# Kernel tuning notes

Measured on AMD Instinct MI355X. Metric: run time of the kernel, lower is better.

Reference implementation:

```python
"""Hybrid streaming-encoder trunk: DEPTH layers of a macaron hybrid block.

Each layer (pre-RMSNorm, plain residual adds):
  x = x + 1/2 * SwiGLU_1(RMSNorm(x))
  h = RMSNorm(x); z = h @ w_in   (single combined projection, columns partitioned)
     head group A (16 channel blocks, width 1024): Griffin recurrent branch
        gelu(gate) * RG-LRU(causal depthwise conv4(x_branch))
     head group B (8 heads x 128, width 1024): chunked attention, chunk 64,
        each chunk attends to itself + previous 8 chunks (gathered 9-chunk band),
        learned per-head relative-position bias on clipped distance
     y = concat(RMSNorm_A(yA), RMSNorm_B(yB)) @ w_out ; x = x + y
  x = x + 1/2 * SwiGLU_2(RMSNorm(x))
Final RMSNorm.

Input x: (BATCH, SEQ, D_MODEL) float32. Output: (BATCH, SEQ, D_MODEL).
Per-layer parameters are stacked along a leading DEPTH axis.
"""
import jax, jax.numpy as jnp
from jax import lax
import numpy as np

D_MODEL = 2048
BATCH = 16
SEQ = 2048
DEPTH = 2

CHUNK = 64
LEFT_CHUNKS = 8
BAND_CHUNKS = LEFT_CHUNKS + 1
D_MIX = D_MODEL
D_LRU = D_MIX // 2
LRU_HEADS = 16
LRU_BLOCK = D_LRU // LRU_HEADS
CONV_WIDTH = 4
LRU_C = 8.0
D_ATT = D_MIX - D_LRU
ATT_HEADS = 8
HEAD_DIM = D_ATT // ATT_HEADS
MAX_REL = 128
N_REL = 2 * MAX_REL + 1
D_FF = 5632
D_IN = 2 * D_LRU + 3 * D_ATT
EPS = 1e-6
NEG_INF = -1e30


def rmsnorm(x, g):
    xf = x.astype(jnp.float32)
    y = xf * lax.rsqrt(jnp.mean(xf * xf, axis=-1, keepdims=True) + EPS)
    return (y * g.astype(jnp.float32)).astype(x.dtype)


def swiglu(h, w_gate, w_up, w_down):
    return (jax.nn.silu(h @ w_gate) * (h @ w_up)) @ w_down


def causal_dwconv(x, w, b):
    s = x.shape[1]
    xp = jnp.pad(x, ((0, 0), (CONV_WIDTH - 1, 0), (0, 0)))
    y = b
    for k in range(CONV_WIDTH):
        y = y + xp[:, k:k + s] * w[k]
    return y


def block_diag_linear(x, w, b):
    bsz, s, _ = x.shape
    xh = x.reshape(bsz, s, LRU_HEADS, LRU_BLOCK)
    return jnp.einsum('bshi,hij->bshj', xh, w).reshape(bsz, s, D_LRU) + b


def _lin_rec_combine(e1, e2):
    a1, b1 = e1
    a2, b2 = e2
    return a1 * a2, a2 * b1 + b2


def rg_lru(x, w_a, b_a, w_x, b_x, lam):
    r = jax.nn.sigmoid(block_diag_linear(x, w_a, b_a)).astype(jnp.float32)
    i = jax.nn.sigmoid(block_diag_linear(x, w_x, b_x)).astype(jnp.float32)
    log_a = -LRU_C * r * jax.nn.softplus(-lam.astype(jnp.float32))
    a = jnp.exp(log_a)
    mult = jnp.sqrt(-jnp.expm1(2.0 * log_a))
    u = mult * i * x.astype(jnp.float32)
    _, h = lax.associative_scan(_lin_rec_combine, (a, u), axis=1)
    return h.astype(x.dtype)


def chunk_attention(q, k, v, rel_table):
    bsz, s, _ = q.shape
    nc = s // CHUNK
    q = q.reshape(bsz, nc, CHUNK, ATT_HEADS, HEAD_DIM)
    k = k.reshape(bsz, nc, CHUNK, ATT_HEADS, HEAD_DIM)
    v = v.reshape(bsz, nc, CHUNK, ATT_HEADS, HEAD_DIM)
    pad = ((0, 0), (LEFT_CHUNKS, 0), (0, 0), (0, 0), (0, 0))
    kp = jnp.pad(k, pad)
    vp = jnp.pad(v, pad)
    band_idx = np.arange(nc)[:, None] + np.arange(BAND_CHUNKS)[None, :]
    nk = BAND_CHUNKS * CHUNK
    kb = kp[:, band_idx].reshape(bsz, nc, nk, ATT_HEADS, HEAD_DIM)
    vb = vp[:, band_idx].reshape(bsz, nc, nk, ATT_HEADS, HEAD_DIM)
    scores = jnp.einsum('bcqhd,bckhd->bhcqk', q, kb).astype(jnp.float32) * (HEAD_DIM ** -0.5)
    key_off = (np.arange(BAND_CHUNKS)[:, None] * CHUNK - LEFT_CHUNKS * CHUNK
               + np.arange(CHUNK)[None, :]).reshape(-1)
    rel = key_off[None, :] - np.arange(CHUNK)[:, None]
    rel_idx = np.clip(rel, -MAX_REL, MAX_REL) + MAX_REL
    bias = rel_table[:, rel_idx].astype(jnp.float32)
    valid = (np.arange(nc)[:, None] - LEFT_CHUNKS + np.arange(BAND_CHUNKS)[None, :]) >= 0
    valid = np.repeat(valid, CHUNK, axis=1)
    scores = scores + bias[None, :, None]
    scores = jnp.where(valid[None, None, :, None, :], scores, NEG_INF)
    p = jax.nn.softmax(scores, axis=-1).astype(v.dtype)
    o = jnp.einsum('bhcqk,bckhd->bcqhd', p, vb)
    return o.reshape(bsz, s, D_ATT)


def setup_inputs(seed: int = 0) -> dict:
    key = jax.random.key(seed)
    ks = jax.random.split(key, 24)
    f32 = jnp.float32

    def nrm(k, shape, fan_in):
        return jax.random.normal(k, shape, f32) * (fan_in ** -0.5)

    def gain(k, shape):
        return 1.0 + 0.02 * jax.random.normal(k, shape, f32)

    u = jax.random.uniform(ks[13], (DEPTH, D_LRU), f32, 0.9, 0.999)
    sig = u ** (1.0 / LRU_C)
    lam = jnp.log(sig) - jnp.log1p(-sig)
    return {
        "x": jax.random.normal(ks[0], (BATCH, SEQ, D_MODEL), f32),
        "ffn1_norm": gain(ks[1], (DEPTH, D_MODEL)),
        "ffn1_w_gate": nrm(ks[2], (DEPTH, D_MODEL, D_FF), D_MODEL),
        "ffn1_w_up": nrm(ks[3], (DEPTH, D_MODEL, D_FF), D_MODEL),
        "ffn1_w_down": nrm(ks[4], (DEPTH, D_FF, D_MODEL), D_FF),
        "mix_norm": gain(ks[5], (DEPTH, D_MODEL)),
        "w_in": nrm(ks[6], (DEPTH, D_MODEL, D_IN), D_MODEL),
        "conv_w": nrm(ks[7], (DEPTH, CONV_WIDTH, D_LRU), CONV_WIDTH),
        "conv_b": 0.01 * jax.random.normal(ks[8], (DEPTH, D_LRU), f32),
        "lru_gate_a_w": nrm(ks[9], (DEPTH, LRU_HEADS, LRU_BLOCK, LRU_BLOCK), LRU_BLOCK),
        "lru_gate_a_b": 0.01 * jax.random.normal(ks[10], (DEPTH, D_LRU), f32),
        "lru_gate_x_w": nrm(ks[11], (DEPTH, LRU_HEADS, LRU_BLOCK, LRU_BLOCK), LRU_BLOCK),
        "lru_gate_x_b": 0.01 * jax.random.normal(ks[12], (DEPTH, D_LRU), f32),
        "lru_lambda": lam,
        "rel_bias": 0.1 * jax.random.normal(ks[14], (DEPTH, ATT_HEADS, N_REL), f32),
        "lru_out_norm": gain(ks[15], (DEPTH, D_LRU)),
        "att_out_norm": gain(ks[16], (DEPTH, D_ATT)),
        "w_out": nrm(ks[17], (DEPTH, D_MIX, D_MODEL), D_MIX),
        "ffn2_norm": gain(ks[18], (DEPTH, D_MODEL)),
        "ffn2_w_gate": nrm(ks[19], (DEPTH, D_MODEL, D_FF), D_MODEL),
        "ffn2_w_up": nrm(ks[20], (DEPTH, D_MODEL, D_FF), D_MODEL),
        "ffn2_w_down": nrm(ks[21], (DEPTH, D_FF, D_MODEL), D_FF),
        "final_norm": gain(ks[22], (D_MODEL,)),
    }


def reference(x, ffn1_norm, ffn1_w_gate, ffn1_w_up, ffn1_w_down, mix_norm, w_in,
              conv_w, conv_b, lru_gate_a_w, lru_gate_a_b, lru_gate_x_w, lru_gate_x_b,
              lru_lambda, rel_bias, lru_out_norm, att_out_norm, w_out,
              ffn2_norm, ffn2_w_gate, ffn2_w_up, ffn2_w_down, final_norm):
    splits = [D_LRU, 2 * D_LRU, 2 * D_LRU + D_ATT, 2 * D_LRU + 2 * D_ATT]
    for l in range(DEPTH):
        h = rmsnorm(x, ffn1_norm[l])
        x = x + 0.5 * swiglu(h, ffn1_w_gate[l], ffn1_w_up[l], ffn1_w_down[l])
        h = rmsnorm(x, mix_norm[l])
        z = h @ w_in[l]
        xl, gl, q, k, v = jnp.split(z, splits, axis=-1)
        xl = causal_dwconv(xl, conv_w[l], conv_b[l])
        y_lru = rg_lru(xl, lru_gate_a_w[l], lru_gate_a_b[l], lru_gate_x_w[l],
                       lru_gate_x_b[l], lru_lambda[l]) * jax.nn.gelu(gl)
        y_att = chunk_attention(q, k, v, rel_bias[l])
        y = jnp.concatenate([rmsnorm(y_lru, lru_out_norm[l]),
                             rmsnorm(y_att, att_out_norm[l])], axis=-1)
        x = x + y @ w_out[l]
        h = rmsnorm(x, ffn2_norm[l])
        x = x + 0.5 * swiglu(h, ffn2_w_gate[l], ffn2_w_up[l], ffn2_w_down[l])
    return rmsnorm(x, final_norm)
```

## Files before the change

kernel.hip:

```cpp
#include <hip/hip_runtime.h>
#include <hip/hip_cooperative_groups.h>
#include <cstdio>
#include <cstdint>
namespace cg = cooperative_groups;

#define LAS __attribute__((address_space(3)))
#define LAUNDER(v) asm volatile("" : "+v"(v))
typedef unsigned short bf16_t;
typedef short bf16x8 __attribute__((ext_vector_type(8)));
typedef float f32x4 __attribute__((ext_vector_type(4)));
typedef float f32x2 __attribute__((ext_vector_type(2)));
typedef unsigned u32x4 __attribute__((ext_vector_type(4)));
typedef unsigned u32x2 __attribute__((ext_vector_type(2)));

constexpr int NB = 16, SEQ = 2048, M = NB * SEQ, D = 2048, FF = 5632, DIN = 5120, DL = 1024, NH = 8, HD = 128, NREL = 257, DEPTH = 2;
constexpr int ZLD = 3072;
constexpr float EPS = 1e-6f;
constexpr float LOG2E = 1.4426950408889634f;

constexpr size_t MiB = 1u << 20;
constexpr size_t SZ_WGU = (size_t)2 * FF * D * 2, SZ_WD = (size_t)D * FF * 2, SZ_WIN = (size_t)DIN * D * 2, SZ_WOUT = (size_t)D * D * 2;
constexpr size_t OFF_WGU1 = 0, OFF_WD1 = OFF_WGU1 + SZ_WGU, OFF_WIN = OFF_WD1 + SZ_WD, OFF_WOUT = OFF_WIN + SZ_WIN, OFF_WGU2 = OFF_WOUT + SZ_WOUT, OFF_WD2 = OFF_WGU2 + SZ_WGU;
constexpr size_t LAYER_W = OFF_WD2 + SZ_WD;
static_assert(LAYER_W == 160 * MiB, "weights per layer");
// ... 329 lines not shown
        if constexpr (ALIGN_EPI) { if (wr == 0) PG8_BAR; }
        if constexpr (!Epi::AFTER_DRAIN) { E(acc, cur, wr, wc, fr, fq); S.done(cur); }
        if constexpr (Epi::MIDK) { if (has_next) E.prep(nxt); }
        if (!has_next) break;
#pragma unroll
        for (int a = 0; a < 2; ++a)
#pragma unroll
            for (int b = 0; b < 2; ++b)
#pragma unroll
                for (int m = 0; m < 4; ++m)
#pragma unroll
                    for (int n = 0; n < 2; ++n) acc[a][b][m][n] = (f32x4){0.f, 0.f, 0.f, 0.f};
        cur = nxt; cA = nA; cB = nB; ++ui;
        if constexpr (ALIGN_EPI) { if (wr == 1) PG8_BAR; }
    }
    PG8_WAIT_V(0);
    if constexpr (!ALIGN_EPI) { if (wr == 0) PG8_BAR; }
    PG8_BAR;
#undef PG8_SA
#undef PG8_SB
#undef PG8_STAGE
#undef PG8_LDA
#undef PG8_LDB
#undef PG8_MMA
#undef PG8_WAIT_V
#undef PG8_WAIT_L
#undef PG8_BAR
#undef PG8_SCHED
}
}

#define LDS_WAIT() asm volatile("s_waitcnt lgkmcnt(0)" ::: "memory")

__device__ __forceinline__ float wave_sum(float v) {
#pragma unroll
    for (int o = 1; o < 64; o <<= 1) v += __shfl_xor(v, o);
    return v;
}

__device__ __forceinline__ void p0_transpose_item(const float* W, const float* gain, int K, int N, bf16_t* WT, int ilv, LAS float* scr, int item, int lane, const float* gain2 = nullptr) {
    const int nblk = N / 32, kb = item / nblk, nb = item % nblk, k0 = 64 * kb, n0 = 32 * nb;
#pragma unroll 8
    for (int i = 0; i < 32; ++i) { const int kk = 2 * i + (lane >> 5); scr[kk * 33 + (lane & 31)] = W[(size_t)(k0 + kk) * N + n0 + (lane & 31)]; }
    LDS_WAIT(); asm volatile("" ::: "memory");
    const int c = lane & 7;
    f32x4 g0 = (f32x4){1.f, 1.f, 1.f, 1.f}, g1 = g0;
    if (gain) { const float* gp = (gain2 && k0 >= 1024) ? gain2 + (k0 - 1024) : gain + k0; g0 = *(const f32x4*)(gp + 8 * c); g1 = *(const f32x4*)(gp + 8 * c + 4); }
#pragma unroll
    for (int j = 0; j < 4; ++j) { const int n = (lane >> 3) + 8 * j; const LAS float* s = scr + (8 * c) * 33 + n;
        u32x4 o; o.x = cvt_pk_bf16(s[0 * 33] * g0.x, s[1 * 33] * g0.y); o.y = cvt_pk_bf16(s[2 * 33] * g0.z, s[3 * 33] * g0.w); o.z = cvt_pk_bf16(s[4 * 33] * g1.x, s[5 * 33] * g1.y); o.w = cvt_pk_bf16(s[6 * 33] * g1.z, s[7 * 33] * g1.w);
        const int nn = n0 + n; const int row = ilv < 0 ? nn : ((nn >> 7) * 256 + (nn & 127) + ilv);
        *(u32x4*)(WT + (size_t)row * K + k0 + 8 * c) = o; }
    LDS_WAIT(); asm volatile("" ::: "memory");
}

__device__ __forceinline__ void rms_rows_bf16(const float* x, const float* g, bf16_t* out, int gw, int NGW, int lane) {
    LAUNDER(lane);
    f32x4 gv[8];
#pragma unroll
    for (int j = 0; j < 8; ++j) gv[j] = *(const f32x4*)(g + 4 * lane + 256 * j);
    for (int m = gw; m < M; m += NGW) {
        const f32x4* xr = (const f32x4*)(x + (size_t)m * D) + lane; f32x4 v[8]; float s = 0.f;
#pragma unroll
        for (int j = 0; j < 8; ++j) { v[j] = xr[64 * j]; s += (v[j].x * v[j].x + v[j].y * v[j].y) + (v[j].z * v[j].z + v[j].w * v[j].w); }
        const float rstd = 1.0f / sqrtf(wave_sum(s) * (1.0f / D) + EPS);
        u32x2* o8 = (u32x2*)(out + (size_t)m * D) + lane;
#pragma unroll
        for (int j = 0; j < 8; ++j) { const f32x4 o = v[j] * rstd * gv[j]; u32x2 w; w.x = cvt_pk_bf16(o.x, o.y); w.y = cvt_pk_bf16(o.z, o.w); o8[64 * j] = w; }
    }
}
__device__ __forceinline__ void cast_rows_bf16(const float* x, bf16_t* out, float* ssq, int gw, int NGW, int lane) {
    LAUNDER(lane);
    for (int m = gw; m < M; m += NGW) {
        const f32x4* xr = (const f32x4*)(x + (size_t)m * D) + lane; f32x4 v[8]; float s = 0.f;
#pragma unroll
        for (int j = 0; j < 8; ++j) { v[j] = xr[64 * j]; s += (v[j].x * v[j].x + v[j].y * v[j].y) + (v[j].z * v[j].z + v[j].w * v[j].w); }
        s = wave_sum(s);
        if (lane == 0) { f32x4* pp = (f32x4*)(ssq + (size_t)m * 8); pp[0] = (f32x4){s, 0.f, 0.f, 0.f}; pp[1] = (f32x4){0.f, 0.f, 0.f, 0.f}; }
        u32x2* o8 = (u32x2*)(out + (size_t)m * D) + lane;
#pragma unroll
        for (int j = 0; j < 8; ++j) { u32x2 w; w.x = cvt_pk_bf16(v[j].x, v[j].y); w.y = cvt_pk_bf16(v[j].z, v[j].w); o8[64 * j] = w; }
    }
}
__device__ __forceinline__ void rms_rows_f32_inplace(float* x, const float* g, int gw, int NGW, int lane) {
    LAUNDER(lane);
    f32x4 gv[8];
#pragma unroll
    for (int j = 0; j < 8; ++j) gv[j] = *(const f32x4*)(g + 4 * lane + 256 * j);
    for (int m = gw; m < M; m += NGW) {
        f32x4* xr = (f32x4*)(x + (size_t)m * D) + lane; f32x4 v[8]; float s = 0.f;
#pragma unroll
        for (int j = 0; j < 8; ++j) { v[j] = xr[64 * j]; s += (v[j].x * v[j].x + v[j].y * v[j].y) + (v[j].z * v[j].z + v[j].w * v[j].w); }
        const float rstd = 1.0f / sqrtf(wave_sum(s) * (1.0f / D) + EPS);
#pragma unroll
        for (int j = 0; j < 8; ++j) xr[64 * j] = v[j] * rstd * gv[j];
    }
}
__device__ __forceinline__ void rms_rows_bf16_to_f32(const bf16_t* x, const float* g, float* out, int gw, int NGW, int lane) {
    LAUNDER(lane);
    f32x4 gv[4][2];
#pragma unroll
    for (int j = 0; j < 4; ++j) { const float* gp = g + 512 * j + 8 * lane; gv[j][0] = *(const f32x4*)gp; gv[j][1] = *(const f32x4*)(gp + 4); }
    for (int m = gw; m < M; m += NGW) {
        const u32x4* xr = (const u32x4*)(x + (size_t)m * D) + lane; u32x4 raw[4]; float s = 0.f;
#pragma unroll
        for (int j = 0; j < 4; ++j) raw[j] = xr[64 * j];
        float v[4][8];
#pragma unroll
        for (int j = 0; j < 4; ++j) {
            v[j][0] = bf_lo(raw[j].x); v[j][1] = bf_hi(raw[j].x); v[j][2] = bf_lo(raw[j].y); v[j][3] = bf_hi(raw[j].y);
            v[j][4] = bf_lo(raw[j].z); v[j][5] = bf_hi(raw[j].z); v[j][6] = bf_lo(raw[j].w); v[j][7] = bf_hi(raw[j].w);
#pragma unroll
            for (int e = 0; e < 8; ++e) s += v[j][e] * v[j][e];
        }
        const float rstd = 1.0f / sqrtf(wave_sum(s) * (1.0f / D) + EPS);
        f32x4* orow = (f32x4*)(out + (size_t)m * D + 8 * lane);
#pragma unroll
        for (int j = 0; j < 4; ++j) {
            orow[128 * j] = (f32x4){v[j][0] * rstd * gv[j][0].x, v[j][1] * rstd * gv[j][0].y, v[j][2] * rstd * gv[j][0].z, v[j][3] * rstd * gv[j][0].w};
            orow[128 * j + 1] = (f32x4){v[j][4] * rstd * gv[j][1].x, v[j][5] * rstd * gv[j][1].y, v[j][6] * rstd * gv[j][1].z, v[j][7] * rstd * gv[j][1].w};
        }
    }
}
__device__ __forceinline__ void ynorm_rows(bf16_t* y, const float* g_lru, const float* g_att, int gw, int NGW, int lane) {
    LAUNDER(lane);
    f32x4 gv[4][2];
#pragma unroll
    for (int j = 0; j < 4; ++j) { const float* gp = (j < 2 ? g_lru + 512 * j : g_att + 512 * (j - 2)) + 8 * lane; gv[j][0] = *(const f32x4*)gp; gv[j][1] = *(const f32x4*)(gp + 4); }
    for (int m = gw; m < M; m += NGW) {
        u32x4* yr = (u32x4*)(y + (size_t)m * D) + lane; u32x4 raw[4]; float s0 = 0.f, s1 = 0.f;
#pragma unroll
        for (int j = 0; j < 4; ++j) raw[j] = yr[64 * j];
        float v[4][8];
#pragma unroll
        for (int j = 0; j < 4; ++j) {
            v[j][0] = bf_lo(raw[j].x); v[j][1] = bf_hi(raw[j].x); v[j][2] = bf_lo(raw[j].y); v[j][3] = bf_hi(raw[j].y);
            v[j][4] = bf_lo(raw[j].z); v[j][5] = bf_hi(raw[j].z); v[j][6] = bf_lo(raw[j].w); v[j][7] = bf_hi(raw[j].w);
            float s = 0.f;
#pragma unroll
            for (int e = 0; e < 8; ++e) s += v[j][e] * v[j][e];
            if (j < 2) s0 += s; else s1 += s;
        }
        const float r0 = 1.0f / sqrtf(wave_sum(s0) * (1.0f / 1024.f) + EPS), r1 = 1.0f / sqrtf(wave_sum(s1) * (1.0f / 1024.f) + EPS);
#pragma unroll
        for (int j = 0; j < 4; ++j) { const float r = j < 2 ? r0 : r1; u32x4 w;
            w.x = cvt_pk_bf16(v[j][0] * r * gv[j][0].x, v[j][1] * r * gv[j][0].y); w.y = cvt_pk_bf16(v[j][2] * r * gv[j][0].z, v[j][3] * r * gv[j][0].w);
            w.z = cvt_pk_bf16(v[j][4] * r * gv[j][1].x, v[j][5] * r * gv[j][1].y); w.w = cvt_pk_bf16(v[j][6] * r * gv[j][1].z, v[j][7] * r * gv[j][1].w);
            yr[64 * j] = w; }
    }
}

constexpr int LM_BIAS = 0;
constexpr int LM_CW = 8448;
constexpr int LM_CB = 9472;
constexpr int LM_P = 10240;
constexpr int LM_H = 18432;
__device__ __forceinline__ void lru_unit(LAS unsigned char* lds, const bf16_t* zm, bf16_t* yraw, float* yp, const float* conv_w, const float* conv_b, const float* wa, const float* ba,
                                         const float* wx, const float* bx, const float* lam, int b, int hb, int tid) {
    LAUNDER(tid);
    const int lane = tid & 63, w = tid >> 6, fr = lane & 15, fq = lane >> 4;
    LAS float* cwL = (LAS float*)(lds + LM_CW); LAS float* cbL = (LAS float*)(lds + LM_CB);
    if (tid < 256) cwL[tid] = conv_w[(tid >> 6) * DL + hb * 64 + (tid & 63)];
    else if (tid < 320) cbL[tid - 256] = conv_b[hb * 64 + tid - 256];
    bf16x8 WA[4][2], WX[4][2];
#pragma unroll
    for (int nt = 0; nt < 4; ++nt)
#pragma unroll
        for (int ks = 0; ks < 2; ++ks) {
            const float* pa = wa + ((size_t)hb * 64 + ks * 32 + 8 * fq) * 64 + nt * 16 + fr; const float* px = wx + ((size_t)hb * 64 + ks * 32 + 8 * fq) * 64 + nt * 16 + fr;
            u32x4 ua, ux;
            ua.x = cvt_pk_bf16(pa[0 * 64], pa[1 * 64]); ua.y = cvt_pk_bf16(pa[2 * 64], pa[3 * 64]); ua.z = cvt_pk_bf16(pa[4 * 64], pa[5 * 64]); ua.w = cvt_pk_bf16(pa[6 * 64], pa[7 * 64]);
            ux.x = cvt_pk_bf16(px[0 * 64], px[1 * 64]); ux.y = cvt_pk_bf16(px[2 * 64], px[3 * 64]); ux.z = cvt_pk_bf16(px[4 * 64], px[5 * 64]); ux.w = cvt_pk_bf16(px[6 * 64], px[7 * 64]);
            WA[nt][ks] = __builtin_bit_cast(bf16x8, ua); WX[nt][ks] = __builtin_bit_cast(bf16x8, ux);
        }
    bf16x8 ID[2];
#pragma unroll
    for (int p = 0; p < 2; ++p)
#pragma unroll
        for (int e = 0; e < 8; ++e) ID[p][e] = (8 * fq + e == 16 * p + fr) ? (short)0x3F80 : (short)0;
    float pba[4], pbx[4], pcl[4];
#pragma unroll
    for (int nt = 0; nt < 4; ++nt) { const int c = hb * 64 + nt * 16 + fr; pba[nt] = ba[c]; pbx[nt] = bx[c]; pcl[nt] = -8.0f * log1pf(expf(-lam[c])); }
    __syncthreads();
    float hin[4] = {0.f, 0.f, 0.f, 0.f};
    const bf16_t* zb = zm + (size_t)b * SEQ * ZLD + hb * 64;
    LAS f32x2* TOT = (LAS f32x2*)(lds + LM_P);
    u32x4 XR[2][4], GR[2];
    {
        const int tA = 16 * w + fr;
#pragma unroll
        for (int ks = 0; ks < 2; ++ks) {
            const int ch0 = ks * 32 + 8 * fq;
#pragma unroll
            for (int tap = 0; tap < 4; ++tap) { const int t = tA - 3 + tap; const int tt = t >= 0 ? t : 0; XR[ks][tap] = *(const u32x4*)(zb + (size_t)tt * ZLD + ch0); }
            GR[ks] = *(const u32x4*)(zb + (size_t)tA * ZLD + 1024 + ch0);
        }
    }
#pragma unroll 1
    for (int sc = 0; sc < 16; ++sc) {
        const int tA = sc * 128 + 16 * w + fr;
        const int tN = sc < 15 ? tA + 128 : tA;
        u32x4 XN[2][4], GN[2];
#pragma unroll
        for (int ks = 0; ks < 2; ++ks) {
            const int ch0 = ks * 32 + 8 * fq;
#pragma unroll
            for (int tap = 0; tap < 4; ++tap) XN[ks][tap] = *(const u32x4*)(zb + (size_t)(tN - 3 + tap) * ZLD + ch0);
            GN[ks] = *(const u32x4*)(zb + (size_t)tN * ZLD + 1024 + ch0);
        }
        bf16x8 XC[2], GL[2];
#pragma unroll
        for (int ks = 0; ks < 2; ++ks) {
            const int ch0 = ks * 32 + 8 * fq;
            const f32x4 c0 = *(const LAS f32x4*)(cbL + ch0), c1 = *(const LAS f32x4*)(cbL + ch0 + 4);
            float a8[8] = {c0.x, c0.y, c0.z, c0.w, c1.x, c1.y, c1.z, c1.w};
#pragma unroll
            for (int tap = 0; tap < 4; ++tap) {
                const bool ok = (tA - 3 + tap) >= 0;
                u32x4 xr = XR[ks][tap];
                if (!ok) xr = (u32x4){0u, 0u, 0u, 0u};
                const f32x4 w0 = *(const LAS f32x4*)(cwL + tap * 64 + ch0), w1 = *(const LAS f32x4*)(cwL + tap * 64 + ch0 + 4);
                a8[0] += w0.x * bf_lo(xr.x); a8[1] += w0.y * bf_hi(xr.x); a8[2] += w0.z * bf_lo(xr.y); a8[3] += w0.w * bf_hi(xr.y);
                a8[4] += w1.x * bf_lo(xr.z); a8[5] += w1.y * bf_hi(xr.z); a8[6] += w1.z * bf_lo(xr.w); a8[7] += w1.w * bf_hi(xr.w);
            }
            u32x4 pk; pk.x = cvt_pk_bf16(a8[0], a8[1]); pk.y = cvt_pk_bf16(a8[2], a8[3]); pk.z = cvt_pk_bf16(a8[4], a8[5]); pk.w = cvt_pk_bf16(a8[6], a8[7]);
            XC[ks] = __builtin_bit_cast(bf16x8, pk);
            GL[ks] = __builtin_bit_cast(bf16x8, GR[ks]);
        }
        float hl[4][4], pc[4][4], gel[4][4], PE[4], HE[4];
        LAS f32x2* totw = TOT + ((sc & 1) * 8 + w) * 64;
#pragma unroll
        for (int nt = 0; nt < 4; ++nt) {
            f32x4 ga = (f32x4){0.f, 0.f, 0.f, 0.f}, gx = ga, xo = ga, go = ga;
#pragma unroll
            for (int ks = 0; ks < 2; ++ks) { ga = __builtin_amdgcn_mfma_f32_16x16x32_bf16(XC[ks], WA[nt][ks], ga, 0, 0, 0); gx = __builtin_amdgcn_mfma_f32_16x16x32_bf16(XC[ks], WX[nt][ks], gx, 0, 0, 0); }
            xo = __builtin_amdgcn_mfma_f32_16x16x32_bf16(XC[nt >> 1], ID[nt & 1], xo, 0, 0, 0);
            go = __builtin_amdgcn_mfma_f32_16x16x32_bf16(GL[nt >> 1], ID[nt & 1], go, 0, 0, 0);
#pragma unroll
            for (int j = 0; j < 4; ++j) {
                const float r = sigmoidf_(ga[j] + pba[nt]), ig = sigmoidf_(gx[j] + pbx[nt]);
                const float la = pcl[nt] * r;
                const float a = fast_exp2(la * LOG2E);
                const float x2 = 2.0f * la;
                float ome = -x2 * (1.0f + x2 * 0.5f * (1.0f + x2 * (1.0f / 3.0f)));
                if (x2 < -0.03f) ome = 1.0f - a * a;
                const float u = sqrtf(ome) * ig * xo[j];
                if (j == 0) { hl[nt][0] = u; pc[nt][0] = a; }
                else { hl[nt][j] = a * hl[nt][j - 1] + u; pc[nt][j] = pc[nt][j - 1] * a; }
                const float gv = go[j];
                gel[nt][j] = gv * sigmoidf_(1.5957691216057308f * (gv + 0.044715f * gv * gv * gv));
            }
            float P = pc[nt][3], H = hl[nt][3];
            { const float Pp = __shfl_up(P, 16), Hp = __shfl_up(H, 16); if (fq >= 1) { H = P * Hp + H; P = P * Pp; } }
            { const float Pp = __shfl_up(P, 32), Hp = __shfl_up(H, 32); if (fq >= 2) { H = P * Hp + H; P = P * Pp; } }
            { float Pe = __shfl_up(P, 16), He = __shfl_up(H, 16); if (fq == 0) { Pe = 1.0f; He = 0.0f; } PE[nt] = Pe; HE[nt] = He; }
            if (fq == 3) totw[nt * 16 + fr] = (f32x2){P, H};
        }
        __syncthreads();
        float psq[4] = {0.f, 0.f, 0.f, 0.f};
#pragma unroll
        for (int nt = 0; nt < 4; ++nt) {
            float hrun = hin[nt], hws = hin[nt];
#pragma unroll
            for (int w2 = 0; w2 < 8; ++w2) { const f32x2 t2 = TOT[((sc & 1) * 8 + w2) * 64 + nt * 16 + fr]; hrun = t2.x * hrun + t2.y; if (w2 + 1 == w) hws = hrun; }
            hin[nt] = hrun;
            const float hs = PE[nt] * hws + HE[nt];
#pragma unroll
            for (int j = 0; j < 4; ++j) {
                const float ov = (hl[nt][j] + pc[nt][j] * hs) * gel[nt][j]; psq[j] += ov * ov;
                const unsigned o = cvt_pk_bf16(ov, 0.f);
                yraw[(size_t)(b * SEQ + sc * 128 + 16 * w + 4 * fq + j) * D + hb * 64 + nt * 16 + fr] = (bf16_t)(o & 0xffffu);
            }
        }
#pragma unroll
        for (int j = 0; j < 4; ++j) { float q = psq[j]; q += __shfl_xor(q, 1); q += __shfl_xor(q, 2); q += __shfl_xor(q, 4); q += __shfl_xor(q, 8);
            if (fr == 0) yp[(size_t)(b * SEQ + sc * 128 + 16 * w + 4 * fq + j) * 24 + hb] = q; }
#pragma unroll
        for (int ks = 0; ks < 2; ++ks) {
#pragma unroll
            for (int tap = 0; tap < 4; ++tap) XR[ks][tap] = XN[ks][tap];
            GR[ks] = GN[ks];
        }
    }
    __syncthreads();
}

constexpr int LM_ATT = 32768;
#define ATT_COMPUTE(FAR) do { \
        bf16x8 Kf[2][4], Vf[8]; \
        _Pragma("unroll") for (int t = 0; t < 2; ++t) _Pragma("unroll") for (int ks = 0; ks < 4; ++ks) Kf[t][ks] = *(const LAS bf16x8*)(sb + (t * 4 + ks) * 1024 + foff); \
        _Pragma("unroll") for (int dt = 0; dt < 8; ++dt) Vf[dt] = *(const LAS bf16x8*)(sb + 8192 + dt * 1024 + foff); \
        f32x4 St[2][2]; \
        _Pragma("unroll") for (int t = 0; t < 2; ++t) _Pragma("unroll") for (int qt = 0; qt < 2; ++qt) { f32x4 s_ = (f32x4){0.f, 0.f, 0.f, 0.f}; \
            _Pragma("unroll") for (int ks = 0; ks < 4; ++ks) s_ = __builtin_amdgcn_mfma_f32_16x16x32_bf16(Kf[t][ks], Q[qt][ks], s_, 0, 0, 0); \
            St[t][qt] = s_; } \
        bf16x8 Pf[2]; \
        _Pragma("unroll") for (int qt = 0; qt < 2; ++qt) { \
            const int qpos = c * 64 + qh * 32 + qt * 16 + fr; \
            float sv[8]; float bm = -1e30f; \
            _Pragma("unroll") for (int t = 0; t < 2; ++t) _Pragma("unroll") for (int j = 0; j < 4; ++j) { float bv_; \
                if (FAR) bv_ = bias0; else { int rel = k0 + 8 * fq + 4 * t + j - qpos; rel = rel < -128 ? -128 : (rel > 128 ? 128 : rel); bv_ = bias[rel + 128]; } \
                const float s_ = St[t][qt][j] * SC + bv_; sv[t * 4 + j] = s_; bm = fmaxf(bm, s_); } \
            bm = fmaxf(bm, __shfl_xor(bm, 16)); bm = fmaxf(bm, __shfl_xor(bm, 32)); \
            const float mn = fmaxf(mrun[qt], bm); const float alpha = fast_exp2(mrun[qt] - mn); mrun[qt] = mn; \
            float ps = 0.f; \
            _Pragma("unroll") for (int e = 0; e < 8; ++e) { sv[e] = fast_exp2(sv[e] - mn); ps += sv[e]; } \
            lrun[qt] = lrun[qt] * alpha + ps; \
            _Pragma("unroll") for (int dt = 0; dt < 8; ++dt) O[dt][qt] = O[dt][qt] * alpha; \
            u32x4 pk; pk.x = cvt_pk_bf16(sv[0], sv[1]); pk.y = cvt_pk_bf16(sv[2], sv[3]); pk.z = cvt_pk_bf16(sv[4], sv[5]); pk.w = cvt_pk_bf16(sv[6], sv[7]); \
            Pf[qt] = __builtin_bit_cast(bf16x8, pk); } \
        _Pragma("unroll") for (int dt = 0; dt < 8; ++dt) _Pragma("unroll") for (int qt = 0; qt < 2; ++qt) O[dt][qt] = __builtin_amdgcn_mfma_f32_16x16x32_bf16(Vf[dt], Pf[qt], O[dt][qt], 0, 0, 0); \
    } while (0)
__device__ __forceinline__ void attn_block(LAS unsigned char* lds, const bf16_t* zm, const bf16_t* Kh, const bf16_t* Vt, bf16_t* yraw, float* yp, const LAS float* biasAll, int b, int h, int g, int tid) {
    LAUNDER(tid);
    const int lane = tid & 63, wave = tid >> 6, fr = lane & 15, fq = lane >> 4;
    const int c = 4 * g + (wave >> 1), qh = wave & 1;
    const LAS float* bias = biasAll + h * NREL;
    const float bias0 = bias[0];
    const float SC = 0.08838834764831845f * LOG2E;
    bf16x8 Q[2][4];
#pragma unroll
    for (int qt = 0; qt < 2; ++qt) { const size_t tok = (size_t)b * SEQ + c * 64 + qh * 32 + qt * 16 + fr;
#pragma unroll
        for (int ks = 0; ks < 4; ++ks) Q[qt][ks] = *(const bf16x8*)(zm + tok * ZLD + 2048 + h * HD + ks * 32 + 8 * fq); }
    f32x4 O[8][2];
#pragma unroll
    for (int dt = 0; dt < 8; ++dt)
#pragma unroll
        for (int qt = 0; qt < 2; ++qt) O[dt][qt] = (f32x4){0.f, 0.f, 0.f, 0.f};
    float mrun[2] = {-1e30f, -1e30f}, lrun[2] = {0.f, 0.f};
    const int lo = g >= 2 ? 4 * g - 8 : 0, nsteps = (4 * g + 4 - lo) * 2;
    const int kr = tid >> 4, c16 = tid & 15;
    const int krho = ((kr >> 3) << 2) | (kr & 3);
    const int kst = ((((kr >> 2) & 1) * 4 + (c16 >> 2)) * 1024) + ((krho * 64 + (c16 & 3) * 16) ^ (krho >= 8 ? 32 : 0));
    const bf16_t* kg = Kh + ((size_t)(b * NH + h) * SEQ + kr) * HD + 8 * c16;
    const int vd = tid >> 2, vq = tid & 3;
    const int vst = 8192 + (vd >> 4) * 1024 + (((vd & 15) * 64 + vq * 16) ^ ((vd & 15) >= 8 ? 32 : 0));
    const bf16_t* vg = Vt + ((size_t)(b * NH + h) * HD + vd) * SEQ + 8 * vq;
    const int foff = (fr * 64 + fq * 16) ^ (fr >= 8 ? 32 : 0);
    LAS unsigned char* st = lds + LM_ATT;
    { const int k0 = lo * 64; const u32x4 kv = *(const u32x4*)(kg + (size_t)k0 * HD); const u32x4 vv = *(const u32x4*)(vg + k0);
      *(LAS u32x4*)(st + kst) = kv; *(LAS u32x4*)(st + vst) = vv; }
    __syncthreads();
#pragma unroll 1
    for (int s = 0; s < nsteps; ++s) {
        const int kc = lo + (s >> 1), k0 = kc * 64 + (s & 1) * 32;
        const int sn = s + 1 < nsteps ? s + 1 : s;
        const int k0n = (lo + (sn >> 1)) * 64 + (sn & 1) * 32;
        const u32x4 kv = *(const u32x4*)(kg + (size_t)k0n * HD); const u32x4 vv = *(const u32x4*)(vg + k0n);
        const LAS unsigned char* sb = st + (s & 1) * 16384;
        if (kc >= c - 8 && kc <= c) {
            if (kc <= c - 3) ATT_COMPUTE(true); else ATT_COMPUTE(false);
        }
        LAS unsigned char* nb = st + ((s + 1) & 1) * 16384;
        *(LAS u32x4*)(nb + kst) = kv; *(LAS u32x4*)(nb + vst) = vv;
        __syncthreads();
    }
#pragma unroll
    for (int qt = 0; qt < 2; ++qt) {
        float l = lrun[qt]; l += __shfl_xor(l, 16); l += __shfl_xor(l, 32);
        const float inv = 1.0f / l;
        bf16_t* op = yraw + ((size_t)b * SEQ + c * 64 + qh * 32 + qt * 16 + fr) * D + 1024 + h * HD + 4 * fq;
        float q = 0.f;
#pragma unroll
        for (int dt = 0; dt < 8; ++dt) { const f32x4 o = O[dt][qt] * inv; u32x2 w; w.x = cvt_pk_bf16(o.x, o.y); w.y = cvt_pk_bf16(o.z, o.w); *(u32x2*)(op + dt * 16) = w; q += (o.x * o.x + o.y * o.y) + (o.z * o.z + o.w * o.w); }
        q += __shfl_xor(q, 16); q += __shfl_xor(q, 32);
        if (fq == 0) yp[((size_t)b * SEQ + c * 64 + qh * 32 + qt * 16 + fr) * 24 + 16 + h] = q;
    }
}
#undef ATT_COMPUTE

#define XB_TMO      128
#define XB_XCNT(j)  (256  + 64 * (j))
#define XB_XSUB(j)  (1280 + 64 * (j))
#define XB_XGEN(j)  (2304 + 64 * (j))
#define XB_TOP      3328
#define XB_TOPGEN   3392
#define XCD_BAR_WORDS 3456
#define XB_SPIN_CAP (1u << 18)
__device__ __forceinline__ unsigned xb_ld(unsigned* p)              { return __hip_atomic_load(p, __ATOMIC_RELAXED, __HIP_MEMORY_SCOPE_AGENT); }
__device__ __forceinline__ unsigned xb_add(unsigned* p, unsigned v) { return __hip_atomic_fetch_add(p, v, __ATOMIC_RELAXED, __HIP_MEMORY_SCOPE_AGENT); }
__device__ __forceinline__ unsigned xb_xcc_id() { return (unsigned)__builtin_amdgcn_s_getreg((3 << 11) | 20) & 0xFu; }
#define XB_SPIN(cond, bar) do { unsigned _sp = 0; while (cond) { __builtin_amdgcn_s_sleep(1); \
    if ((++_sp & 255u) == 0u) { if (xb_ld(&(bar)[XB_TMO])) break; if (_sp > XB_SPIN_CAP) { atomicAdd(&(bar)[XB_TMO], 1u); break; } } } } while (0)
struct XcdBarrier { unsigned* bar; unsigned x; volatile LAS unsigned* st; };
__device__ __forceinline__ XcdBarrier xcd_barrier_post(unsigned* bar, volatile LAS unsigned* st) {
    XcdBarrier b; b.bar = bar; b.x = xb_xcc_id(); b.st = st;
    if (threadIdx.x == 0) (void)xb_add(&bar[XB_XCNT(b.x)], 1u);
    return b;
}
__device__ __forceinline__ void xcd_barrier_complete(unsigned* bar, unsigned x, unsigned& nloc, unsigned& nx) {
    const unsigned G = gridDim.x * gridDim.y * gridDim.z;
    unsigned sum, cnt, mine, sp = 0u;
    for (;;) {
        sum = 0u; cnt = 0u; mine = 0u;
#pragma unroll
        for (unsigned j = 0; j < 16; ++j) { const unsigned c = xb_ld(&bar[XB_XCNT(j)]); sum += c; cnt += (c > 0u) ? 1u : 0u; mine = (j == x) ? c : mine; }
        if (sum == G) break;
        __builtin_amdgcn_s_sleep(1);
        if ((++sp & 255u) == 0u) { if (xb_ld(&bar[XB_TMO])) break; if (sp > XB_SPIN_CAP) { atomicAdd(&bar[XB_TMO], 1u); break; } }
    }
    nloc = mine > 0u ? mine : 1u; nx = cnt > 0u ? cnt : 1u;
}
__device__ __forceinline__ void xcd_barrier(const XcdBarrier& b) {
    asm volatile("s_waitcnt vmcnt(0)" ::: "memory");
    __syncthreads();
    if (threadIdx.x == 0) {
        unsigned* bar = b.bar;
        __builtin_amdgcn_s_waitcnt(0);
        unsigned nloc = b.st[0], nx = b.st[1];
        if (nloc == 0u) { xcd_barrier_complete(bar, b.x, nloc, nx); b.st[0] = nloc; b.st[1] = nx; }
        const unsigned old = xb_add(&bar[XB_XSUB(b.x)], 1u);
        const unsigned gen = old / nloc;
        if (old + 1u == (gen + 1u) * nloc) {
            __builtin_amdgcn_fence(__ATOMIC_RELEASE, "agent");
            asm volatile("s_waitcnt vmcnt(0)" ::: "memory");
            const unsigned og = xb_add(&bar[XB_TOP], 1u);
            const unsigned tg = og / nx;
            if (og + 1u == (tg + 1u) * nx) xb_add(&bar[XB_TOPGEN], 1u);
            else XB_SPIN(xb_ld(&bar[XB_TOPGEN]) == tg, bar);
            __builtin_amdgcn_fence(__ATOMIC_ACQUIRE, "agent");
            xb_add(&bar[XB_XGEN(b.x)], 1u);
            asm volatile("s_waitcnt vmcnt(0)" ::: "memory");
        } else {
            XB_SPIN(xb_ld(&bar[XB_XGEN(b.x)]) == gen, bar);
            __builtin_amdgcn_fence(__ATOMIC_ACQUIRE, "agent");
            asm volatile("s_waitcnt vmcnt(0)" ::: "memory");
        }
    }
    __syncthreads();
}

struct Args { const float* in[23]; float* out; unsigned char* ws; int pad0, pad1; };

__global__ void __launch_bounds__(NTHREADS, 2) mk_fwd(Args args) {
    extern __shared__ __attribute__((aligned(16))) unsigned char lds_raw[];
    LAS unsigned char* lds = (LAS unsigned char*)lds_raw;
    cg::grid_group grid = cg::this_grid();
    const int tid = threadIdx.x, lane = tid & 63, wave = __builtin_amdgcn_readfirstlane(tid >> 6);
    const int G = gridDim.x, bx = blockIdx.x;
    const int gw = bx * NWAVES + wave, NGW = G * NWAVES;
    typedef const float* cfp;
    const __attribute__((address_space(4))) cfp* inp = (const __attribute__((address_space(4))) cfp*)__builtin_amdgcn_kernarg_segment_ptr();
#define INP(k) (inp[k])
#define LAUNDER_S(v) asm volatile("" : "+s"(v))
    unsigned char* ws = args.ws;
    float* out = args.out;
    volatile LAS unsigned* bst = (volatile LAS unsigned*)(lds + 131072 + 64);
    if (tid < 2) bst[tid] = 0u;
    __syncthreads();
    if (bx == 0) for (int i = tid; i < XCD_BAR_WORDS; i += NTHREADS) ((unsigned*)(ws + WS_CTL))[i] = 0u;
#define GRID_BAR() do { XcdBarrier xb_; xb_.bar = (unsigned*)(args.ws + WS_CTL); xb_.x = xb_xcc_id(); xb_.st = (volatile LAS unsigned*)(lds + 131072 + 64); xcd_barrier(xb_); } while (0)
    bf16_t* HID = (bf16_t*)(ws + WS_BIG); bf16_t* ZM = (bf16_t*)(ws + WS_BIG); bf16_t* VT = (bf16_t*)(ws + WS_VT); bf16_t* KH = (bf16_t*)(ws + WS_KH); bf16_t* HB = (bf16_t*)(ws + WS_H); bf16_t* HB2 = (bf16_t*)(ws + WS_H2); float* SSQ = (float*)(ws + WS_SSQ); float* YP = (float*)(ws + WS_YP);

    {
        LAS float* scr = (LAS float*)(lds + wave * 16384);
        constexpr int I_G = (D / 64) * (FF / 32), I_D = (FF / 64) * (D / 32), I_IN = (D / 64) * (DIN / 32), I_O = (D / 64) * (D / 32);
        constexpr int PER_LAYER = 4 * I_G + 2 * I_D + I_IN + I_O;
        for (int it = gw; it < DEPTH * PER_LAYER; it += NGW) {
            const int l = it / PER_LAYER; int r = it % PER_LAYER;
            unsigned char* wl = ws + (size_t)l * LAYER_W;
            if (r < I_G) { p0_transpose_item(INP(2) + (size_t)l * D * FF, INP(1) + (size_t)l * D, D, FF, (bf16_t*)(wl + OFF_WGU1), 0, scr, r, lane); continue; } r -= I_G;
            if (r < I_G) { p0_transpose_item(INP(3) + (size_t)l * D * FF, INP(1) + (size_t)l * D, D, FF, (bf16_t*)(wl + OFF_WGU1), 128, scr, r, lane); continue; } r -= I_G;
            if (r < I_D) { p0_transpose_item(INP(4) + (size_t)l * FF * D, nullptr, FF, D, (bf16_t*)(wl + OFF_WD1), -1, scr, r, lane); continue; } r -= I_D;
            if (r < I_IN) { p0_transpose_item(INP(6) + (size_t)l * D * DIN, INP(5) + (size_t)l * D, D, DIN, (bf16_t*)(wl + OFF_WIN), -1, scr, r, lane); continue; } r -= I_IN;
            if (r < I_O) { p0_transpose_item(INP(17) + (size_t)l * D * D, INP(15) + (size_t)l * DL, D, D, (bf16_t*)(wl + OFF_WOUT), -1, scr, r, lane, INP(16) + (size_t)l * DL); continue; } r -= I_O;
            if (r < I_G) { p0_transpose_item(INP(19) + (size_t)l * D * FF, INP(18) + (size_t)l * D, D, FF, (bf16_t*)(wl + OFF_WGU2), 0, scr, r, lane); continue; } r -= I_G;
            if (r < I_G) { p0_transpose_item(INP(20) + (size_t)l * D * FF, INP(18) + (size_t)l * D, D, FF, (bf16_t*)(wl + OFF_WGU2), 128, scr, r, lane); continue; } r -= I_G;
            p0_transpose_item(INP(21) + (size_t)l * FF * D, nullptr, FF, D, (bf16_t*)(wl + OFF_WD2), -1, scr, r, lane);
        }
        cast_rows_bf16(INP(0), HB, SSQ, gw, NGW, lane);
    }
    grid.sync();
    (void)xcd_barrier_post((unsigned*)(ws + WS_CTL), bst);

#pragma unroll 1
    for (int l = 0; l < DEPTH; ++l) {
        unsigned char* wl = ws + (size_t)l * LAYER_W;
#pragma unroll 1
        for (int f = 0; f < 2; ++f) {
            LAUNDER_S(inp);
            {
                pg8::Gemm g{HB, (const bf16_t*)(wl + (f ? OFF_WGU2 : OFF_WGU1)), M, 2 * FF, D}; pg8::StaticOrder S; S.init(M, 2 * FF, G, bx);
                { if (tid == 0) *(volatile LAS int*)(lds + pg8::LDS_RSPM) = -1; __syncthreads(); }
                pg8::EpiSwiGLU E{HID, FF, SSQ + (size_t)(3 * l + (f ? 2 : 0)) * M * 8, lds};
                pg8::gemm_phase<pg8::EpiSwiGLU, pg8::StaticOrder, true, true>(lds, g, S, E);
            }
            GRID_BAR();
            {
                pg8::Gemm g{HID, (const bf16_t*)(wl + (f ? OFF_WD2 : OFF_WD1)), M, D, FF}; pg8::StaticOrder S; S.init(M, D, G, bx);
                pg8::EpiResid<true> E{HB, SSQ + (size_t)(3 * l + (f ? 3 : 1)) * M * 8, lds};
                pg8::gemm_phase<pg8::EpiResid<true>, pg8::StaticOrder, true, true>(lds, g, S, E);
            }
            GRID_BAR();
            if (f == 0) {
                {
                    pg8::Gemm g{HB, (const bf16_t*)(wl + OFF_WIN), M, DIN, D}; pg8::StaticOrder S; S.init(M, DIN, G, bx);
                    { if (tid == 0) *(volatile LAS int*)(lds + pg8::LDS_RSPM) = -1; __syncthreads(); }
                    pg8::EpiZ E{ZM, VT, KH, SSQ + (size_t)(3 * l + 1) * M * 8, lds};
                    pg8::gemm_phase<pg8::EpiZ, pg8::StaticOrder, true, true>(lds, g, S, E);
                }
                GRID_BAR();
                {
                    LAS float* biasL = (LAS float*)(lds + LM_BIAS);
                    const float* rb = INP(14) + (size_t)l * NH * NREL;
                    int tid_m = tid; LAUNDER(tid_m);
                    for (int i = tid_m; i < NH * NREL; i += NTHREADS) biasL[i] = rb[i] * LOG2E;
                    __syncthreads();
                    for (int u = bx; u < NB * 16; u += G)
                        lru_unit(lds, ZM, HB2, YP, INP(7) + (size_t)l * 4 * DL, INP(8) + (size_t)l * DL, INP(9) + (size_t)l * 16 * 64 * 64, INP(10) + (size_t)l * DL,
                                 INP(11) + (size_t)l * 16 * 64 * 64, INP(12) + (size_t)l * DL, INP(13) + (size_t)l * DL, u >> 4, u & 15, tid);
                    for (int bu = bx; bu < 1024; bu += G) {
                        const int kk = bu >> 8, bxv = bu & 255;
                        const int ag = ((bxv & 7) + 2 * kk) & 7, ap = (bxv >> 3) + 32 * kk;
                        attn_block(lds, ZM, KH, VT, HB2, YP, biasL, ap >> 3, ap & 7, ag, tid);
                    }
                }
                GRID_BAR();
                {
                    pg8::Gemm g{HB2, (const bf16_t*)(wl + OFF_WOUT), M, D, D}; pg8::StaticOrder S; S.init(M, D, G, bx);
                    { if (tid == 0) *(volatile LAS int*)(lds + pg8::LDS_RS2PM) = -1; __syncthreads(); }
                    pg8::EpiResidY E{HB, SSQ + (size_t)(3 * l + 2) * M * 8, YP, lds};
                    { pg8::Unit u0; if (S.next(0, u0)) E.prep(u0); }
                    pg8::gemm_phase<pg8::EpiResidY, pg8::StaticOrder, true, true>(lds, g, S, E);
                }
                GRID_BAR();
            } else {
                if (l + 1 == DEPTH) rms_rows_bf16_to_f32(HB, INP(22), out, gw, NGW, lane);
            }
        }
    }
}

extern "C" void kernel_launch(void* const* d_in, const int* in_sizes, int n_in, void* d_out, int out_size, void* d_ws, size_t ws_size, hipStream_t stream) {
    static int grid = 0;
    if (grid == 0) {
        if (n_in != 23 || in_sizes[0] != M * D || out_size != M * D || ws_size < WS_END) {
            fprintf(stderr, "kernel_launch: unexpected shapes: n_in %d in0 %d out %d ws %zu (need %zu)\n", n_in, n_in > 0 ? in_sizes[0] : -1, out_size, ws_size, (size_t)WS_END); grid = -1; return; }
        int dev = 0, cus = 0, per_cu = 0;
        hipGetDevice(&dev); hipDeviceGetAttribute(&cus, hipDeviceAttributeMultiprocessorCount, dev);
        if (hipFuncSetAttribute((const void*)mk_fwd, hipFuncAttributeMaxDynamicSharedMemorySize, LDS_BYTES) != hipSuccess) fprintf(stderr, "kernel_launch: hipFuncSetAttribute failed\n");
        if (hipOccupancyMaxActiveBlocksPerMultiprocessor(&per_cu, (const void*)mk_fwd, NTHREADS, LDS_BYTES) != hipSuccess || per_cu < 1) { fprintf(stderr, "kernel_launch: occupancy query gave %d\n", per_cu); per_cu = 1; }
        (void)hipGetLastError();
        grid = cus * per_cu;
        if (grid > 256) grid = 256;
    }
    if (grid < 0) return;
    Args a{};
    for (int i = 0; i < 23; ++i) a.in[i] = (const float*)d_in[i];
    a.out = (float*)d_out; a.ws = (unsigned char*)d_ws;
    void* kargs[] = {&a};
    hipError_t e = hipLaunchCooperativeKernel((const void*)mk_fwd, dim3(grid), dim3(NTHREADS), kargs, LDS_BYTES, stream);
    if (e != hipSuccess) fprintf(stderr, "kernel_launch: cooperative launch failed: %s (grid %d)\n", hipGetErrorString(e), grid);
}
```

Measured before the change: 10.07 ms.

## Stage full 64-key chunks per barrier and lazily rescale softmax accumulators

The attention loop now loads and double-buffers whole 64-key chunks (two 32-key halves) per iteration, halving the number of block barriers and global-load rounds. The online softmax only raises the running max when a new max exceeds it by more than a threshold, and a wave-wide ballot skips the O/l rescaling otherwise. This doubles the LDS staging footprint, and the delayed max allows exponentials up to 2^8 before normalization, which slightly changes numerical behavior.

```diff
diff --git a/kernel.hip b/kernel.hip
--- a/kernel.hip
+++ b/kernel.hip
@@ -655,11 +655,12 @@
                 if (FAR) bv_ = bias0; else { int rel = k0 + 8 * fq + 4 * t + j - qpos; rel = rel < -128 ? -128 : (rel > 128 ? 128 : rel); bv_ = bias[rel + 128]; } \
                 const float s_ = St[t][qt][j] * SC + bv_; sv[t * 4 + j] = s_; bm = fmaxf(bm, s_); } \
             bm = fmaxf(bm, __shfl_xor(bm, 16)); bm = fmaxf(bm, __shfl_xor(bm, 32)); \
-            const float mn = fmaxf(mrun[qt], bm); const float alpha = fast_exp2(mrun[qt] - mn); mrun[qt] = mn; \
+            const float mn = (bm > mrun[qt] + 8.0f) ? bm : mrun[qt];     \
+            if (__builtin_amdgcn_ballot_w64(mn != mrun[qt]) != 0ull) { const float alpha = fast_exp2(mrun[qt] - mn); mrun[qt] = mn; lrun[qt] = lrun[qt] * alpha; \
+                _Pragma("unroll") for (int dt = 0; dt < 8; ++dt) O[dt][qt] = O[dt][qt] * alpha; } \
             float ps = 0.f; \
             _Pragma("unroll") for (int e = 0; e < 8; ++e) { sv[e] = fast_exp2(sv[e] - mn); ps += sv[e]; } \
-            lrun[qt] = lrun[qt] * alpha + ps; \
-            _Pragma("unroll") for (int dt = 0; dt < 8; ++dt) O[dt][qt] = O[dt][qt] * alpha; \
+            lrun[qt] = lrun[qt] + ps; \
             u32x4 pk; pk.x = cvt_pk_bf16(sv[0], sv[1]); pk.y = cvt_pk_bf16(sv[2], sv[3]); pk.z = cvt_pk_bf16(sv[4], sv[5]); pk.w = cvt_pk_bf16(sv[6], sv[7]); \
             Pf[qt] = __builtin_bit_cast(bf16x8, pk); } \
         _Pragma("unroll") for (int dt = 0; dt < 8; ++dt) _Pragma("unroll") for (int qt = 0; qt < 2; ++qt) O[dt][qt] = __builtin_amdgcn_mfma_f32_16x16x32_bf16(Vf[dt], Pf[qt], O[dt][qt], 0, 0, 0); \
@@ -682,7 +683,7 @@
 #pragma unroll
         for (int qt = 0; qt < 2; ++qt) O[dt][qt] = (f32x4){0.f, 0.f, 0.f, 0.f};
     float mrun[2] = {-1e30f, -1e30f}, lrun[2] = {0.f, 0.f};
-    const int lo = g >= 2 ? 4 * g - 8 : 0, nsteps = (4 * g + 4 - lo) * 2;
+    const int lo = g >= 2 ? 4 * g - 8 : 0, nch = 4 * g + 4 - lo;
     const int kr = tid >> 4, c16 = tid & 15;
     const int krho = ((kr >> 3) << 2) | (kr & 3);
     const int kst = ((((kr >> 2) & 1) * 4 + (c16 >> 2)) * 1024) + ((krho * 64 + (c16 & 3) * 16) ^ (krho >= 8 ? 32 : 0));
@@ -692,21 +693,25 @@
     const bf16_t* vg = Vt + ((size_t)(b * NH + h) * HD + vd) * SEQ + 8 * vq;
     const int foff = (fr * 64 + fq * 16) ^ (fr >= 8 ? 32 : 0);
     LAS unsigned char* st = lds + LM_ATT;
-    { const int k0 = lo * 64; const u32x4 kv = *(const u32x4*)(kg + (size_t)k0 * HD); const u32x4 vv = *(const u32x4*)(vg + k0);
-      *(LAS u32x4*)(st + kst) = kv; *(LAS u32x4*)(st + vst) = vv; }
+    { const int k0 = lo * 64;
+      const u32x4 kv0 = *(const u32x4*)(kg + (size_t)k0 * HD), kv1 = *(const u32x4*)(kg + (size_t)(k0 + 32) * HD); const u32x4 vv0 = *(const u32x4*)(vg + k0), vv1 = *(const u32x4*)(vg + k0 + 32);
+      *(LAS u32x4*)(st + kst) = kv0; *(LAS u32x4*)(st + vst) = vv0; *(LAS u32x4*)(st + 16384 + kst) = kv1; *(LAS u32x4*)(st + 16384 + vst) = vv1; }
     __syncthreads();
 #pragma unroll 1
-    for (int s = 0; s < nsteps; ++s) {
-        const int kc = lo + (s >> 1), k0 = kc * 64 + (s & 1) * 32;
-        const int sn = s + 1 < nsteps ? s + 1 : s;
-        const int k0n = (lo + (sn >> 1)) * 64 + (sn & 1) * 32;
-        const u32x4 kv = *(const u32x4*)(kg + (size_t)k0n * HD); const u32x4 vv = *(const u32x4*)(vg + k0n);
-        const LAS unsigned char* sb = st + (s & 1) * 16384;
+    for (int ci = 0; ci < nch; ++ci) {
+        const int kc = lo + ci;
+        const int k0n = (lo + (ci + 1 < nch ? ci + 1 : ci)) * 64;
+        const u32x4 kv0 = *(const u32x4*)(kg + (size_t)k0n * HD), kv1 = *(const u32x4*)(kg + (size_t)(k0n + 32) * HD); const u32x4 vv0 = *(const u32x4*)(vg + k0n), vv1 = *(const u32x4*)(vg + k0n + 32);
         if (kc >= c - 8 && kc <= c) {
-            if (kc <= c - 3) ATT_COMPUTE(true); else ATT_COMPUTE(false);
-        }
-        LAS unsigned char* nb = st + ((s + 1) & 1) * 16384;
-        *(LAS u32x4*)(nb + kst) = kv; *(LAS u32x4*)(nb + vst) = vv;
+            const bool farc = kc <= c - 3;
+#pragma unroll 1
+            for (int hf = 0; hf < 2; ++hf) {
+                const LAS unsigned char* sb = st + (ci & 1) * 32768 + hf * 16384; const int k0 = kc * 64 + hf * 32;
+                if (farc) ATT_COMPUTE(true); else ATT_COMPUTE(false);
+            }
+        }
+        LAS unsigned char* nb = st + ((ci + 1) & 1) * 32768;
+        *(LAS u32x4*)(nb + kst) = kv0; *(LAS u32x4*)(nb + vst) = vv0; *(LAS u32x4*)(nb + 16384 + kst) = kv1; *(LAS u32x4*)(nb + 16384 + vst) = vv1;
         __syncthreads();
     }
 #pragma unroll
```

Measured after the change: 10.06 ms. Within noise of the previous version (-0.1%).
